# Optimization experiments

Measured on AMD Instinct MI355X. Metric: run time of the kernel, lower is better.

## Reference

```python
import math
import jax, jax.numpy as jnp
from jax import lax

D_MODEL = 1024
BATCH = 16
SEQ = 256
DEPTH = 2
DEC_BATCH = 4
DEC_SEQ = 2048
PAST_LEN = 256

GRID_W = 64
HEAD_DIM = 64
GQA_Q_HEADS = 8
GQA_KV_HEADS = 2
MLA_HEADS = 8
MLA_Q_RANK = 384
MLA_KV_RANK = 256
MLA_NOPE = 64
MLA_ROPE = 32
MLA_V = 64
HY_CH = 512
HY_ORDER = 2
HY_BANDS = 8
HY_EMB = 1 + 2 * HY_BANDS
HY_FFN = 64
HY_TARGET = 1e-2
HY_FAST_DECAY_PCT = 0.3
HY_SLOW_DECAY_PCT = 1.5
N_BRANCH = 3
BRANCH_W = 512
FFN_DIM = 2816
ROPE_THETA = 10000.0
Q_BLOCK = 128
EPS = 1e-6
MOD_CHUNKS = 6
SPLIT_SIZES = (GQA_Q_HEADS * HEAD_DIM, GQA_KV_HEADS * HEAD_DIM, GQA_KV_HEADS * HEAD_DIM,
               MLA_Q_RANK, MLA_KV_RANK, MLA_ROPE, 3 * HY_CH, N_BRANCH * D_MODEL)
IN_COLS = sum(SPLIT_SIZES)


def _split_points():
    pts, acc = [], 0
    for s in SPLIT_SIZES[:-1]:
        acc += s
        pts.append(acc)
    return pts


def rms_norm(x, g):
    xf = x.astype(jnp.float32)
    y = xf * lax.rsqrt(jnp.mean(xf * xf, axis=-1, keepdims=True) + EPS)
    return (y * g.astype(jnp.float32)).astype(x.dtype)


def grid_rope(L, rot_dim):
    rows = L // GRID_W
    row = jnp.repeat(jnp.arange(rows, dtype=jnp.float32), GRID_W)
    col = jnp.tile(jnp.arange(GRID_W, dtype=jnp.float32), rows)
    axis_dim = rot_dim // 2
    inv = ROPE_THETA ** (-jnp.arange(0, axis_dim, 2, dtype=jnp.float32) / axis_dim)
    ang = jnp.concatenate([row[:, None] * inv, col[:, None] * inv], axis=-1)
    return jnp.cos(ang), jnp.sin(ang)


def apply_rope(x, rope):
    cos, sin = rope
    shp = x.shape
    xr = x.astype(jnp.float32).reshape(shp[:-1] + (shp[-1] // 2, 2))
    x0, x1 = xr[..., 0], xr[..., 1]
    c = cos[:, None, :]
    s = sin[:, None, :]
    out = jnp.stack([x0 * c - x1 * s, x0 * s + x1 * c], axis=-1).reshape(shp)
    return out.astype(x.dtype)


def blocked_attention(q, k, v, scale):
    B, Lq, H, Dk = q.shape
    Hkv = k.shape[2]
    G = H // Hkv
    Dv = v.shape[-1]
    nb = Lq // Q_BLOCK
    qb = jnp.moveaxis(q.reshape(B, nb, Q_BLOCK, Hkv, G, Dk), 1, 0)

    def one_block(qblk):
        s = jnp.einsum("bqhgd,bkhd->bhgqk", qblk, k, preferred_element_type=jnp.float32) * scale
        p = jax.nn.softmax(s, axis=-1).astype(v.dtype)
        return jnp.einsum("bhgqk,bkhd->bqhgd", p, v)

    o = lax.map(one_block, qb)
    return jnp.moveaxis(o, 0, 1).reshape(B, Lq, H, Dv)


def dwconv3(x, w, b):
    xp = jnp.pad(x, ((0, 0), (1, 1), (0, 0)))
    return xp[:, :-2] * w[0] + xp[:, 1:-1] * w[1] + xp[:, 2:] * w[2] + b


def hyena_filters(L, w1, b1, w2, b2, w3, freq):
    f32 = jnp.float32
    t = jnp.arange(L, dtype=f32)
    tn = t / max(L - 1, 1)
    bands = jnp.linspace(1e-4, HY_BANDS - 1, HY_BANDS, dtype=f32)
    ang = (2.0 * math.pi / L) * t[:, None] * bands[None, :]
    z = jnp.concatenate([tn[:, None], jnp.cos(ang), -jnp.sin(ang)], axis=-1)
    freq = freq.astype(f32)
    h = jnp.sin(freq[0] * (z @ w1.astype(f32) + b1.astype(f32)))
    h = jnp.sin(freq[1] * (h @ w2.astype(f32) + b2.astype(f32)))
    h = (h @ w3.astype(f32)).reshape(L, 2, HY_ORDER, HY_CH)
    min_decay = math.log(HY_TARGET) / HY_FAST_DECAY_PCT
    max_decay = math.log(HY_TARGET) / HY_SLOW_DECAY_PCT
    deltas = jnp.abs(jnp.linspace(min_decay, max_decay, HY_CH, dtype=f32))
    window = jnp.exp(-tn[:, None] * deltas[None, :])
    h = h * window[:, None, None, :]
    fwd = h[:, 0]
    bwd = h[1:, 1]
    l1 = jnp.sum(jnp.abs(fwd), axis=0) + jnp.sum(jnp.abs(bwd), axis=0) + EPS
    fwd = fwd / l1
    bwd = bwd / l1
    kern = jnp.concatenate([fwd, jnp.zeros((1, HY_ORDER, HY_CH), f32), bwd[::-1]], axis=0)
    return jnp.fft.rfft(kern, axis=0)


def long_conv(u, kf):
    L = u.shape[1]
    uf = jnp.fft.rfft(u.astype(jnp.float32), n=2 * L, axis=1)
    return jnp.fft.irfft(uf * kf[None], n=2 * L, axis=1)[:, :L].astype(u.dtype)


def hyena_branch(hy_in, lp):
    L = hy_in.shape[1]
    u = dwconv3(hy_in, lp["hy_short_w"], lp["hy_short_b"])
    v, x1, x2 = jnp.split(u, 3, axis=-1)
    kf = hyena_filters(L, lp["hy_w1"], lp["hy_b1"], lp["hy_w2"], lp["hy_b2"], lp["hy_w3"], lp["hy_freq"])
    z = v
    for n, gate in enumerate((x1, x2)):
        z = gate * (long_conv(z, kf[:, n]) + lp["hy_bias"][n] * z)
    return z


def token_mixers(h, lp, ctx_cache, rope_a, rope_b):
    B, L, _ = h.shape
    proj = h @ lp["w_in"]
    q_a, k_a, v_a, cq, ckv, kpe, hy_in, gates = jnp.split(proj, _split_points(), axis=-1)
    q_a = rms_norm(q_a.reshape(B, L, GQA_Q_HEADS, HEAD_DIM), lp["gqa_q_norm"])
    k_a = rms_norm(k_a.reshape(B, L, GQA_KV_HEADS, HEAD_DIM), lp["gqa_k_norm"])
    v_a = v_a.reshape(B, L, GQA_KV_HEADS, HEAD_DIM)
    cq = rms_norm(cq, lp["mla_q_norm"])
    q_b = (cq @ lp["mla_w_uq"]).reshape(B, L, MLA_HEADS, MLA_NOPE + MLA_ROPE)
    q_nope, q_pe = q_b[..., :MLA_NOPE], q_b[..., MLA_NOPE:]
    ckv = rms_norm(ckv, lp["mla_kv_norm"])
    kpe = kpe[:, :, None, :]
    if ctx_cache is None:
        new_ctx = (k_a, v_a, ckv, kpe[:, :, 0])
        keys_a, vals_a, ckv_all, kpe_all = k_a, v_a, ckv, kpe
    else:
        new_ctx = None
        q_a = apply_rope(q_a, rope_a)
        q_pe = apply_rope(q_pe, rope_b)
        c_k, c_v, c_ckv, c_kpe = ctx_cache
        keys_a = jnp.concatenate([c_k, apply_rope(k_a, rope_a)], axis=1)
        vals_a = jnp.concatenate([c_v, v_a], axis=1)
        ckv_all = jnp.concatenate([c_ckv, ckv], axis=1)
        kpe_all = jnp.concatenate([c_kpe[:, :, None, :], apply_rope(kpe, rope_b)], axis=1)
    o_a = blocked_attention(q_a, keys_a, vals_a, HEAD_DIM ** -0.5).reshape(B, L, BRANCH_W)
    kv = (ckv_all @ lp["mla_w_ukv"]).reshape(B, -1, MLA_HEADS, MLA_NOPE + MLA_V)
    k_b = jnp.concatenate([kv[..., :MLA_NOPE], jnp.broadcast_to(kpe_all, kv.shape[:-1] + (MLA_ROPE,))], axis=-1)
    q_b = jnp.concatenate([q_nope, q_pe], axis=-1)
    o_b = blocked_attention(q_b, k_b, kv[..., MLA_NOPE:], (MLA_NOPE + MLA_ROPE) ** -0.5).reshape(B, L, BRANCH_W)
    o_c = hyena_branch(hy_in, lp)
    branches = jnp.einsum("nblc,ncd->nbld", jnp.stack([o_a, o_b, o_c]), lp["w_branch"])
    g = jax.nn.sigmoid(gates.reshape(B, L, N_BRANCH, D_MODEL))
    merged = jnp.einsum("blnd,nbld->bld", g, branches)
    return merged @ lp["w_out"], new_ctx


def conv_ffn(h, lp):
    u = dwconv3(h @ lp["ffn_up"], lp["ffn_conv_w"], lp["ffn_conv_b"])
    a, g = jnp.split(u, 2, axis=-1)
    return (jax.nn.silu(g) * a) @ lp["ffn_down"]


def trunk_layer(x, cond, lp, ctx_cache, rope_a, rope_b):
    mod = (jax.nn.silu(cond) @ lp["w_mod"] + lp["b_mod"])[:, None, :]
    sh1, sc1, g1, sh2, sc2, g2 = jnp.split(mod, MOD_CHUNKS, axis=-1)
    h = rms_norm(x, lp["norm1"]) * (1 + sc1) + sh1
    o, new_ctx = token_mixers(h, lp, ctx_cache, rope_a, rope_b)
    x = x + g1 * o
    h = rms_norm(x, lp["norm2"]) * (1 + sc2) + sh2
    x = x + g2 * conv_ffn(h, lp)
    return x, new_ctx


def setup_inputs(seed: int = 0) -> dict:
    key = jax.random.key(seed)
    keys = iter(jax.random.split(key, 48))
    f32 = jnp.float32
    D = D_MODEL

    def nrm(shape, scale):
        return jax.random.normal(next(keys), shape, f32) * scale

    def gain(shape):
        return 1.0 + nrm(shape, 0.05)

    return {
        "x_prompt": nrm((BATCH, SEQ, D), 1.0),
        "x_sample": nrm((DEC_BATCH, DEC_SEQ, D), 1.0),
        "cache_gqa_k": nrm((DEC_BATCH, DEPTH, PAST_LEN, GQA_KV_HEADS, HEAD_DIM), 1.0),
        "cache_gqa_v": nrm((DEC_BATCH, DEPTH, PAST_LEN, GQA_KV_HEADS, HEAD_DIM), 1.0),
        "cache_mla_ckv": nrm((DEC_BATCH, DEPTH, PAST_LEN, MLA_KV_RANK), 1.0),
        "cache_mla_kpe": nrm((DEC_BATCH, DEPTH, PAST_LEN, MLA_ROPE), 1.0),
        "c": nrm((DEC_BATCH, D), 1.0),
        "c_ctx": nrm((D,), 1.0),
        "w_mod": nrm((DEPTH, D, MOD_CHUNKS * D), 0.5 * D ** -0.5),
        "b_mod": nrm((DEPTH, MOD_CHUNKS * D), 0.01),
        "norm1": gain((DEPTH, D)),
        "norm2": gain((DEPTH, D)),
        "w_in": nrm((DEPTH, D, IN_COLS), D ** -0.5),
        "gqa_q_norm": gain((DEPTH, HEAD_DIM)),
        "gqa_k_norm": gain((DEPTH, HEAD_DIM)),
        "mla_q_norm": gain((DEPTH, MLA_Q_RANK)),
        "mla_kv_norm": gain((DEPTH, MLA_KV_RANK)),
        "mla_w_uq": nrm((DEPTH, MLA_Q_RANK, MLA_HEADS * (MLA_NOPE + MLA_ROPE)), MLA_Q_RANK ** -0.5),
        "mla_w_ukv": nrm((DEPTH, MLA_KV_RANK, MLA_HEADS * (MLA_NOPE + MLA_V)), MLA_KV_RANK ** -0.5),
        "hy_short_w": nrm((DEPTH, 3, 3 * HY_CH), 3 ** -0.5),
        "hy_short_b": nrm((DEPTH, 3 * HY_CH), 0.02),
        "hy_w1": nrm((DEPTH, HY_EMB, HY_FFN), HY_EMB ** -0.5),
        "hy_b1": nrm((DEPTH, HY_FFN), 0.1),
        "hy_w2": nrm((DEPTH, HY_FFN, HY_FFN), HY_FFN ** -0.5),
        "hy_b2": nrm((DEPTH, HY_FFN), 0.1),
        "hy_w3": nrm((DEPTH, HY_FFN, 2 * HY_ORDER * HY_CH), HY_FFN ** -0.5),
        "hy_freq": gain((DEPTH, 2, HY_FFN)),
        "hy_bias": nrm((DEPTH, HY_ORDER, HY_CH), 0.5),
        "w_branch": nrm((DEPTH, N_BRANCH, BRANCH_W, D), BRANCH_W ** -0.5),
        "w_out": nrm((DEPTH, D, D), D ** -0.5),
        "ffn_up": nrm((DEPTH, D, 2 * FFN_DIM), D ** -0.5),
        "ffn_conv_w": nrm((DEPTH, 3, 2 * FFN_DIM), 3 ** -0.5),
        "ffn_conv_b": nrm((DEPTH, 2 * FFN_DIM), 0.02),
        "ffn_down": nrm((DEPTH, FFN_DIM, D), FFN_DIM ** -0.5),
        "final_norm": gain((D,)),
    }


def reference(x_prompt, x_sample, cache_gqa_k, cache_gqa_v, cache_mla_ckv, cache_mla_kpe, c, c_ctx,
              w_mod, b_mod, norm1, norm2, w_in, gqa_q_norm, gqa_k_norm, mla_q_norm, mla_kv_norm,
              mla_w_uq, mla_w_ukv, hy_short_w, hy_short_b, hy_w1, hy_b1, hy_w2, hy_b2, hy_w3, hy_freq,
              hy_bias, w_branch, w_out, ffn_up, ffn_conv_w, ffn_conv_b, ffn_down, final_norm):
    L_lat = x_sample.shape[1]
    rope_a = grid_rope(L_lat, HEAD_DIM)
    rope_b = grid_rope(L_lat, MLA_ROPE)
    xp = x_prompt
# ... rest of the reference not shown
```

## Files before the change

kernel.hip:

```cpp
#include <hip/hip_runtime.h>
#include <hip/hip_cooperative_groups.h>
#include <cstdio>
#include <cstdint>
namespace cg = cooperative_groups;
namespace pg8 {
#define PG8_LAS __attribute__((address_space(3)))
typedef unsigned short bf16_t;
typedef short bf16x8 __attribute__((ext_vector_type(8)));
typedef float f32x4 __attribute__((ext_vector_type(4)));
typedef unsigned u32x4 __attribute__((ext_vector_type(4)));
constexpr int BM = 256, BK = 64, HALF = 128, HTB = HALF * BK * 2  , STAGE_BYTES = 8 * HTB, NXCD = 8, WGM = 8;

__host__ __device__ __forceinline__ int lds_byte(int r, int c) { const int st = (r >> 4) * 2 + (c >> 5), rr = r & 15, cc = c & 31, ob = rr * 64 + cc * 2; return st * 1024 + (ob ^ (((ob >> 9) & 1) << 5)); }
__host__ __device__ __forceinline__ void stage_rc(int b, int& R, int& C) { const int st = b / 1024, sb = b % 1024, swz = sb ^ (((sb >> 9) & 1) << 5); R = (st >> 1) * 16 + swz / 64; C = (st & 1) * 32 + (swz % 64) / 2; }
__host__ __device__ __forceinline__ int perm32(int rho) { const int n = rho >> 4, i = rho & 15; return 8 * (i >> 2) + 4 * n + (i & 3); }

struct Unit { int pm, pn; };
struct Gemm { const bf16_t* A; const bf16_t* Bt; int M, N, K, lda, ldb; };

struct StaticOrder {
    int nM, nN, nwg, G, c;
    __host__ __device__ void init(int M, int N, int G_, int c_) { nM = M / BM; nN = N / BM; nwg = nM * nN; G = G_; c = c_; }
    __host__ __device__ bool next(int i, Unit& u) const {
        const long L = (long)i * G + c; if (L >= nwg) return false;
        int wgid = (int)L; { const int q = nwg / NXCD, r = nwg % NXCD, xcd = wgid % NXCD, off = wgid / NXCD; wgid = (xcd < r ? xcd * (q + 1) : r * (q + 1) + (xcd - r) * q) + off; }
        const int nig = WGM * nN, gid = wgid / nig, fm = gid * WGM, gsz = (nM - fm) < WGM ? (nM - fm) : WGM;
        u.pm = fm + ((wgid % nig) % gsz); u.pn = (wgid % nig) / gsz; return true;
    }
    __device__ __forceinline__ void a_ready(const Unit&) const {}
    __device__ __forceinline__ void done(const Unit&) const {}
};

#ifndef GAS
#define GAS __attribute__((address_space(1)))
#endif
typedef float f32x2v __attribute__((ext_vector_type(2)));
typedef __bf16 bf16x2v __attribute__((ext_vector_type(2)));
__device__ __forceinline__ unsigned cvt_pk_bf16(float lo, float hi) { const f32x2v v = {lo, hi}; const bf16x2v b = __builtin_convertvector(v, bf16x2v); return __builtin_bit_cast(unsigned, b); }
__device__ __forceinline__ float sigm(float x) { return __builtin_amdgcn_rcpf(1.f + __expf(-x)); }
#define EPI_FOR _Pragma("unroll") for (int ai = 0; ai < 2; ++ai) _Pragma("unroll") for (int m = 0; m < 4; ++m) _Pragma("unroll") for (int bj = 0; bj < 2; ++bj)

template <int ACT  > struct EpiStore {
    static constexpr bool PERM = true, AFTER_DRAIN = false;
    bf16_t* O; int ld;
    __device__ __forceinline__ void operator()(const f32x4 (&acc)[2][2][4][2], const Unit& u, int wr, int wc, int fr, int fq) const {
        const int row0 = u.pm * BM + wr * 64 + fr, col0 = u.pn * BM + wc * 32 + 8 * fq;
        EPI_FOR { f32x4 v0 = acc[ai][bj][m][0], v1 = acc[ai][bj][m][1];
            if (ACT == 1) { v0 = (f32x4){sigm(v0[0]), sigm(v0[1]), sigm(v0[2]), sigm(v0[3])}; v1 = (f32x4){sigm(v1[0]), sigm(v1[1]), sigm(v1[2]), sigm(v1[3])}; }
            u32x4 w; w.x = cvt_pk_bf16(v0[0], v0[1]); w.y = cvt_pk_bf16(v0[2], v0[3]); w.z = cvt_pk_bf16(v1[0], v1[1]); w.w = cvt_pk_bf16(v1[2], v1[3]);
            *(GAS u32x4*)(O + (size_t)(row0 + ai * HALF + m * 16) * ld + col0 + bj * HALF) = w; }
    }
};
struct EpiSeg {
    static constexpr bool PERM = true, AFTER_DRAIN = false;
    bf16_t *QA, *KV, *CQ, *CKV, *HY;
    __device__ __forceinline__ void operator()(const f32x4 (&acc)[2][2][4][2], const Unit& u, int wr, int wc, int fr, int fq) const {
        bf16_t* base; int ld, coff; const int pn = u.pn;
        if (pn < 2) { base = QA; ld = 512; coff = 256 * pn; } else if (pn == 2) { base = KV; ld = 256; coff = 0; } else if (pn < 5) { base = CQ; ld = 512; coff = 256 * (pn - 3); }
        else if (pn == 5) { base = CKV; ld = 256; coff = 0; } else { base = HY; ld = 1536; coff = 256 * (pn - 6); }
        const int row0 = u.pm * BM + wr * 64 + fr, col0 = coff + wc * 32 + 8 * fq;
        EPI_FOR { const f32x4 v0 = acc[ai][bj][m][0], v1 = acc[ai][bj][m][1];
            u32x4 w; w.x = cvt_pk_bf16(v0[0], v0[1]); w.y = cvt_pk_bf16(v0[2], v0[3]); w.z = cvt_pk_bf16(v1[0], v1[1]); w.w = cvt_pk_bf16(v1[2], v1[3]);
            *(GAS u32x4*)(base + (size_t)(row0 + ai * HALF + m * 16) * ld + col0 + bj * HALF) = w; }
    }
};
struct EpiGate {
    static constexpr bool PERM = true, AFTER_DRAIN = false;
    bf16_t* S0;
    __device__ __forceinline__ void operator()(const f32x4 (&acc)[2][2][4][2], const Unit& u, int wr, int wc, int fr, int fq) const {
        const int n = u.pn >> 2; bf16_t* base = (bf16_t*)((unsigned char*)S0 + (size_t)n * (72u << 20) - (size_t)(n >> 1) * (48u << 20));
        const int row0 = u.pm * BM + wr * 64 + fr, col0 = (u.pn & 3) * BM + wc * 32 + 8 * fq;
        EPI_FOR { f32x4 v0 = acc[ai][bj][m][0], v1 = acc[ai][bj][m][1];
            v0 = (f32x4){sigm(v0[0]), sigm(v0[1]), sigm(v0[2]), sigm(v0[3])}; v1 = (f32x4){sigm(v1[0]), sigm(v1[1]), sigm(v1[2]), sigm(v1[3])};
            u32x4 w; w.x = cvt_pk_bf16(v0[0], v0[1]); w.y = cvt_pk_bf16(v0[2], v0[3]); w.z = cvt_pk_bf16(v1[0], v1[1]); w.w = cvt_pk_bf16(v1[2], v1[3]);
            *(GAS u32x4*)(base + (size_t)(row0 + ai * HALF + m * 16) * 1024 + col0 + bj * HALF) = w; }
    }
};
struct EpiMerge {
    static constexpr bool PERM = true, AFTER_DRAIN = false;
    const bf16_t* S; bf16_t* M; int MODE;
    __device__ __forceinline__ void operator()(const f32x4 (&acc)[2][2][4][2], const Unit& u, int wr, int wc, int fr, int fq) const {
        const int row0 = u.pm * BM + wr * 64 + fr, col0 = u.pn * BM + wc * 32 + 8 * fq;
        EPI_FOR { const size_t off = (size_t)(row0 + ai * HALF + m * 16) * 1024 + col0 + bj * HALF;
            const u32x4 sw = *(const GAS u32x4*)(S + off);
            f32x4 s0 = (f32x4){__uint_as_float(sw.x << 16), __uint_as_float(sw.x & 0xffff0000u), __uint_as_float(sw.y << 16), __uint_as_float(sw.y & 0xffff0000u)};
            f32x4 s1 = (f32x4){__uint_as_float(sw.z << 16), __uint_as_float(sw.z & 0xffff0000u), __uint_as_float(sw.w << 16), __uint_as_float(sw.w & 0xffff0000u)};
            f32x4 v0 = acc[ai][bj][m][0] * s0, v1 = acc[ai][bj][m][1] * s1;
            if (MODE >= 1) { const u32x4 mw = *(const GAS u32x4*)(M + off);
                v0 = v0 + (f32x4){__uint_as_float(mw.x << 16), __uint_as_float(mw.x & 0xffff0000u), __uint_as_float(mw.y << 16), __uint_as_float(mw.y & 0xffff0000u)};
                v1 = v1 + (f32x4){__uint_as_float(mw.z << 16), __uint_as_float(mw.z & 0xffff0000u), __uint_as_float(mw.w << 16), __uint_as_float(mw.w & 0xffff0000u)}; }
            u32x4 w; w.x = cvt_pk_bf16(v0[0], v0[1]); w.y = cvt_pk_bf16(v0[2], v0[3]); w.z = cvt_pk_bf16(v1[0], v1[1]); w.w = cvt_pk_bf16(v1[2], v1[3]); *(GAS u32x4*)(M + off) = w; }
    }
};
struct EpiResid {
    static constexpr bool PERM = true, AFTER_DRAIN = false;
    float* X; const float* gate;
    __device__ __forceinline__ void operator()(const f32x4 (&acc)[2][2][4][2], const Unit& u, int wr, int wc, int fr, int fq) const {
        const int row0 = u.pm * BM + wr * 64 + fr, col0 = u.pn * BM + wc * 32 + 8 * fq;
        const int mrow = (u.pm < 16) ? 0 : 1 + ((u.pm - 16) >> 3);
        const float* gp = gate + (size_t)mrow * 6144 + col0;
        f32x4 g[2][2];
#pragma unroll
        for (int bj = 0; bj < 2; ++bj) { g[bj][0] = *(const GAS f32x4*)(gp + bj * HALF); g[bj][1] = *(const GAS f32x4*)(gp + bj * HALF + 4); }
        EPI_FOR { float* xp = X + (size_t)(row0 + ai * HALF + m * 16) * 1024 + col0 + bj * HALF;
            const f32x4 x0 = *(const GAS f32x4*)xp, x1 = *(const GAS f32x4*)(xp + 4);
            *(GAS f32x4*)xp = x0 + g[bj][0] * acc[ai][bj][m][0]; *(GAS f32x4*)(xp + 4) = x1 + g[bj][1] * acc[ai][bj][m][1]; }
    }
};

template <class Epi, class Sched, bool ALIGN_EPI = false, bool SP2 = false>
__device__ __forceinline__ void gemm_phase(PG8_LAS unsigned char* lds, const Gemm g, const Sched& S, const Epi& E) {
    int tid_l = threadIdx.x; asm volatile("" : "+v"(tid_l));
    const int tid = tid_l, wid = __builtin_amdgcn_readfirstlane(tid >> 6), lane = tid & 63, wr = wid >> 2, wc = wid & 3, fr = lane & 15, fq = lane >> 4;
    const int K = g.K, nt = K / BK;
    unsigned voffA[2], voffB[2];
#pragma unroll
    for (int i = 0; i < 2; ++i) { int R, C; stage_rc(tid * 16 + i * 8192, R, C); const int Rb = Epi::PERM ? ((R & ~31) + perm32(R & 31)) : R;
        voffA[i] = (unsigned)(R * g.lda + C) * 2u; voffB[i] = (unsigned)(Rb * g.ldb + C) * 2u; }
    const size_t kstep = (size_t)(BK * 2);
    const size_t hstepA = (size_t)HALF * g.lda * 2, hstepB = (size_t)HALF * g.ldb * 2;
    const size_t tstepA = 2 * hstepA, tstepB = 2 * hstepB;
    const unsigned ldsw = (unsigned)wid * 1024u;
    const int aoff = lds_byte(wr * 64 + fr, fq * 8), boff = lds_byte(wc * 32 + fr, fq * 8);
#define PG8_SA(b, h) (((b) * 2 + (h)) * HTB)
#define PG8_SB(b, h) ((4 + (b) * 2 + (h)) * HTB)
#define PG8_STAGE(bufoff, gbase, voff) do { _Pragma("unroll") for (int _i = 0; _i < 2; ++_i) \
        __builtin_amdgcn_global_load_lds((const unsigned*)((const char*)(gbase) + (voff)[_i]), (PG8_LAS unsigned*)(lds + (bufoff) + ldsw + _i * 8192), 16, 0, 0); } while (0)
#define PG8_LDA(dst, b, h) do { _Pragma("unroll") for (int m = 0; m < 4; ++m) _Pragma("unroll") for (int k = 0; k < 2; ++k) dst[m][k] = *(const PG8_LAS bf16x8*)(lds + PG8_SA(b, h) + aoff + m * 2048 + k * 1024); } while (0)
#define PG8_LDB(dst, b, h) do { _Pragma("unroll") for (int n = 0; n < 2; ++n) _Pragma("unroll") for (int k = 0; k < 2; ++k) dst[n][k] = *(const PG8_LAS bf16x8*)(lds + PG8_SB(b, h) + boff + n * 2048 + k * 1024); } while (0)
#define PG8_MMA(ai, bj, At, Bt) do { __builtin_amdgcn_s_setprio(1); _Pragma("unroll") for (int m = 0; m < 4; ++m) _Pragma("unroll") for (int n = 0; n < 2; ++n) _Pragma("unroll") for (int k = 0; k < 2; ++k) \
        acc[ai][bj][m][n] = __builtin_amdgcn_mfma_f32_16x16x32_bf16(Bt[n][k], At[m][k], acc[ai][bj][m][n], 0, 0, 0); __builtin_amdgcn_s_setprio(0); } while (0)
#define PG8_WAIT_V(n) asm volatile("s_waitcnt vmcnt(" #n ")" ::: "memory")
#define PG8_WAIT_L(n) asm volatile("s_waitcnt lgkmcnt(" #n ")" ::: "memory")
#define PG8_BAR __builtin_amdgcn_s_barrier()
#define PG8_SCHED __builtin_amdgcn_sched_barrier(0)
    Unit cur, nxt; int ui = 0;
    if (!S.next(0, cur)) return;
    f32x4 acc[2][2][4][2];
#pragma unroll
    for (int a = 0; a < 2; ++a)
#pragma unroll
        for (int b = 0; b < 2; ++b)
#pragma unroll
            for (int m = 0; m < 4; ++m)
#pragma unroll
                for (int n = 0; n < 2; ++n) acc[a][b][m][n] = (f32x4){0.f, 0.f, 0.f, 0.f};
    bf16x8 At[4][2], B0[2][2], B1[2][2];
    const char* cA = (const char*)g.A + (size_t)cur.pm * tstepA; const char* cB = (const char*)g.Bt + (size_t)cur.pn * tstepB;
    S.a_ready(cur);
    if constexpr (SP2) {
        PG8_STAGE(PG8_SB(0, 0), cB, voffB); PG8_STAGE(PG8_SB(0, 1), cB + hstepB, voffB); PG8_STAGE(PG8_SA(0, 0), cA, voffA); PG8_STAGE(PG8_SA(0, 1), cA + hstepA, voffA);
        if (wr == 1) PG8_BAR;
        PG8_WAIT_V(2); PG8_BAR;
        PG8_STAGE(PG8_SB(1, 0), cB + kstep, voffB); PG8_STAGE(PG8_SA(1, 0), cA + kstep, voffA); PG8_STAGE(PG8_SB(1, 1), cB + hstepB + kstep, voffB);
        PG8_WAIT_V(6); PG8_BAR;
    } else {
        PG8_STAGE(PG8_SB(0, 0), cB, voffB); PG8_STAGE(PG8_SA(0, 0), cA, voffA); PG8_STAGE(PG8_SB(0, 1), cB + hstepB, voffB); PG8_STAGE(PG8_SA(0, 1), cA + hstepA, voffA);
        if (wr == 1) PG8_BAR;
        PG8_WAIT_V(4); PG8_BAR;
        PG8_STAGE(PG8_SB(1, 0), cB + kstep, voffB); PG8_STAGE(PG8_SA(1, 0), cA + kstep, voffA); PG8_STAGE(PG8_SB(1, 1), cB + hstepB + kstep, voffB);
        PG8_WAIT_V(6); PG8_BAR;
    }
    for (;;) {
        const bool has_next = S.next(ui + 1, nxt);
        const char* nA = has_next ? (const char*)g.A + (size_t)nxt.pm * tstepA : cA; const char* nB = has_next ? (const char*)g.Bt + (size_t)nxt.pn * tstepB : cB;
        for (int t = 0; t < nt; t += 2) {
            const bool last = (t == nt - 2);
            const char* a1 = cA + (size_t)(t + 1) * kstep;
            const char* a2 = last ? nA : cA + (size_t)(t + 2) * kstep; const char* b2 = last ? nB : cB + (size_t)(t + 2) * kstep;
            const char* a3 = a2 + kstep; const char* b3 = b2 + kstep;
            if (last && has_next) S.a_ready(nxt);
            if constexpr (SP2) {
            PG8_LDB(B0, 0, 0); PG8_LDB(B1, 0, 1); PG8_SCHED; PG8_LDA(At, 0, 0); PG8_STAGE(PG8_SA(1, 1), a1 + hstepA, voffA);
            PG8_WAIT_V(8); PG8_WAIT_L(0); PG8_BAR; PG8_MMA(0, 0, At, B0); PG8_MMA(0, 1, At, B1); PG8_BAR; PG8_SCHED;
            PG8_LDA(At, 0, 1); PG8_STAGE(PG8_SB(0, 0), b2, voffB); PG8_STAGE(PG8_SB(0, 1), b2 + hstepB, voffB); PG8_STAGE(PG8_SA(0, 0), a2, voffA);
            PG8_WAIT_V(8); PG8_WAIT_L(0); PG8_BAR; PG8_MMA(1, 0, At, B0); PG8_MMA(1, 1, At, B1); PG8_BAR; PG8_SCHED;
            PG8_LDB(B0, 1, 0); PG8_LDB(B1, 1, 1); PG8_SCHED; PG8_LDA(At, 1, 0); PG8_STAGE(PG8_SA(0, 1), a2 + hstepA, voffA);
            PG8_WAIT_V(8); PG8_WAIT_L(0); PG8_BAR; PG8_MMA(0, 0, At, B0); PG8_MMA(0, 1, At, B1); PG8_BAR; PG8_SCHED;
            PG8_LDA(At, 1, 1); PG8_STAGE(PG8_SB(1, 0), b3, voffB); PG8_STAGE(PG8_SB(1, 1), b3 + hstepB, voffB); PG8_STAGE(PG8_SA(1, 0), a3, voffA);
            PG8_WAIT_V(8); PG8_WAIT_L(0); PG8_BAR; PG8_MMA(1, 0, At, B0); PG8_MMA(1, 1, At, B1); PG8_BAR; PG8_SCHED;
            } else {
            PG8_LDB(B0, 0, 0); PG8_SCHED; PG8_LDA(At, 0, 0); PG8_STAGE(PG8_SA(1, 1), a1 + hstepA, voffA);
            PG8_WAIT_L(8); PG8_BAR; PG8_WAIT_L(0); PG8_MMA(0, 0, At, B0); PG8_BAR; PG8_SCHED;
            PG8_LDB(B1, 0, 1); PG8_STAGE(PG8_SB(0, 0), b2, voffB);
            PG8_BAR; PG8_WAIT_L(0); PG8_MMA(0, 1, At, B1); PG8_BAR;
            PG8_LDA(At, 0, 1); PG8_STAGE(PG8_SA(0, 0), a2, voffA);
            PG8_BAR; PG8_WAIT_L(0); PG8_MMA(1, 0, At, B0); PG8_BAR; PG8_SCHED;
            PG8_STAGE(PG8_SB(0, 1), b2 + hstepB, voffB);
            PG8_WAIT_V(6); PG8_BAR; PG8_MMA(1, 1, At, B1); PG8_BAR;
            PG8_LDB(B0, 1, 0); PG8_SCHED; PG8_LDA(At, 1, 0); PG8_STAGE(PG8_SA(0, 1), a2 + hstepA, voffA);
            PG8_WAIT_L(8); PG8_BAR; PG8_WAIT_L(0); PG8_MMA(0, 0, At, B0); PG8_BAR; PG8_SCHED;
            PG8_LDB(B1, 1, 1); PG8_STAGE(PG8_SB(1, 0), b3, voffB);
            PG8_BAR; PG8_WAIT_L(0); PG8_MMA(0, 1, At, B1); PG8_BAR;
            PG8_LDA(At, 1, 1); PG8_STAGE(PG8_SA(1, 0), a3, voffA);
            PG8_BAR; PG8_WAIT_L(0); PG8_MMA(1, 0, At, B0); PG8_BAR; PG8_SCHED;
            PG8_STAGE(PG8_SB(1, 1), b3 + hstepB, voffB);
            PG8_WAIT_V(6); PG8_BAR; PG8_MMA(1, 1, At, B1); PG8_BAR;
            }
// ... 412 lines not shown
#pragma unroll
    for (int i = 0; i < 16; ++i) { o0[i] = 0.f; o1[i] = 0.f; }
    float mrun = -__builtin_inff(), lrun = 0.f;
    v4u rk, rv, rp = (v4u){0u, 0u, 0u, 0u};
    const int ntile = nkeys >> 6;
#define ATT_LOAD(kt) do { const int key0 = (kt) * 64; rk = *(const GAS v4u*)(Kp + (size_t)(key0 + kkey) * kpitch + 8 * kch); rv = *(const GAS v4u*)(Vt + (size_t)kkey * vpitch + key0 + 8 * kch); \
        if (DK == 96 && tid < 256) rp = *(const GAS v4u*)(Kpe + (size_t)(key0 + pkey) * 32 + 8 * pch); } while (0)
#define ATT_WRITE(buf) do { *(LAS v4u*)(lds + (buf) * 13312 + kkey * 208 + kch * 16) = rk; \
        { LAS unsigned char* vw = lds + 26624 + (buf) * 9216 + kkey * 144 + (kch >> 1) * 32 + (kch & 1) * 8; *(LAS v2u*)vw = (v2u){rv.x, rv.y}; *(LAS v2u*)(vw + 16) = (v2u){rv.z, rv.w}; } \
        if (DK == 96 && tid < 256) *(LAS v4u*)(lds + (buf) * 13312 + pkey * 208 + 128 + pch * 16) = rp; } while (0)
    ATT_LOAD(0); ATT_WRITE(0); __syncthreads();
    for (int kt = 0; kt < ntile; ++kt) {
        const int buf = kt & 1;
        if (kt + 1 < ntile) ATT_LOAD(kt + 1);
        const LAS unsigned char* kb = lds + buf * 13312; const LAS unsigned char* vb = lds + 26624 + buf * 9216;
        f32x16 s0, s1;
#pragma unroll
        for (int i = 0; i < 16; ++i) { s0[i] = 0.f; s1[i] = 0.f; }
#pragma unroll
        for (int s = 0; s < NS; ++s) {
            const bf16x8 a0 = *(const LAS bf16x8*)(kb + r * 208 + (16 * s + 8 * h) * 2), a1 = *(const LAS bf16x8*)(kb + (32 + r) * 208 + (16 * s + 8 * h) * 2);
            s0 = __builtin_amdgcn_mfma_f32_32x32x16_bf16(a0, qf[s], s0, 0, 0, 0); s1 = __builtin_amdgcn_mfma_f32_32x32x16_bf16(a1, qf[s], s1, 0, 0, 0); }
        float mx = s0[0];
#pragma unroll
        for (int i = 1; i < 16; ++i) mx = fmaxf(mx, s0[i]);
#pragma unroll
        for (int i = 0; i < 16; ++i) mx = fmaxf(mx, s1[i]);
        mx = fmaxf(mx, __shfl_xor(mx, 32));
        const float mnew = fmaxf(mrun, mx), alpha = __builtin_amdgcn_exp2f((mrun - mnew) * sl2), nm = mnew * sl2;
        float sum = 0.f;
#pragma unroll
        for (int i = 0; i < 16; ++i) { s0[i] = __builtin_amdgcn_exp2f(s0[i] * sl2 - nm); s1[i] = __builtin_amdgcn_exp2f(s1[i] * sl2 - nm); sum += s0[i] + s1[i]; }
        lrun = lrun * alpha + sum; mrun = mnew;
#pragma unroll
        for (int i = 0; i < 16; ++i) { o0[i] *= alpha; o1[i] *= alpha; }
#pragma unroll
        for (int sub = 0; sub < 2; ++sub) {
#pragma unroll
            for (int s2 = 0; s2 < 2; ++s2) {
                const v4u pw = (sub == 0) ? (v4u){cvtpk(s0[8 * s2], s0[8 * s2 + 1]), cvtpk(s0[8 * s2 + 2], s0[8 * s2 + 3]), cvtpk(s0[8 * s2 + 4], s0[8 * s2 + 5]), cvtpk(s0[8 * s2 + 6], s0[8 * s2 + 7])}
                                          : (v4u){cvtpk(s1[8 * s2], s1[8 * s2 + 1]), cvtpk(s1[8 * s2 + 2], s1[8 * s2 + 3]), cvtpk(s1[8 * s2 + 4], s1[8 * s2 + 5]), cvtpk(s1[8 * s2 + 6], s1[8 * s2 + 7])};
                const bf16x8 pb = __builtin_bit_cast(bf16x8, pw);
                const int kofs = (32 * sub + 16 * s2 + 8 * h) * 2;
#pragma unroll
                for (int slab = 0; slab < 2; ++slab) {
                    const bf16x8 va = *(const LAS bf16x8*)(vb + (32 * slab + r) * 144 + kofs);
                    if (slab == 0) o0 = __builtin_amdgcn_mfma_f32_32x32x16_bf16(va, pb, o0, 0, 0, 0); else o1 = __builtin_amdgcn_mfma_f32_32x32x16_bf16(va, pb, o1, 0, 0, 0); } } }
        if (kt + 1 < ntile) ATT_WRITE(buf ^ 1);
        __syncthreads();
    }
#undef ATT_LOAD
#undef ATT_WRITE
    const float ltot = lrun + __shfl_xor(lrun, 32), inv = 1.f / ltot;
    bf16* orow = Op + (size_t)(wave * 32 + r) * opitch;
#pragma unroll
    for (int g4 = 0; g4 < 4; ++g4) {
        *(GAS v2u*)(orow + 8 * g4 + 4 * h) = (v2u){pk2(o0[4 * g4] * inv, o0[4 * g4 + 1] * inv), pk2(o0[4 * g4 + 2] * inv, o0[4 * g4 + 3] * inv)};
        *(GAS v2u*)(orow + 32 + 8 * g4 + 4 * h) = (v2u){pk2(o1[4 * g4] * inv, o1[4 * g4 + 1] * inv), pk2(o1[4 * g4 + 2] * inv, o1[4 * g4 + 3] * inv)}; }
}

template <bool LAT>
__device__ __forceinline__ void hyena_unit(const Args& a, int l, int c, LAS unsigned char* lds, int tid) {
    constexpr int L = LAT ? 2048 : 256, NB = LAT ? 4 : 16, NE = L / 16, NCH = L / 4, NW = LAT ? 8 : 4, ASH = LAT ? 2 : 4, MG = LAT ? 224 : 32  , UP = L + 2 * MG + 8  , GS = 514  ;
    asm volatile("" : "+v"(tid));
    const int lane = tid & 63, wave = tid >> 6, r = lane & 31, h = lane >> 5;
    const bf16* UT = (const bf16*)(a.ws + WS_UT) + (LAT ? UT_LAT : 0);
    GAS bf16* OC = (GAS bf16*)(a.ws + WS_OC);
    const float* HID = (const float*)(a.ws + WS_HID) + ((size_t)l * 2304 + (LAT ? 256 : 0)) * 64;
    LAS bf16* U = (LAS bf16*)lds; LAS bf16* X = (LAS bf16*)(lds + 20096); LAS float* FT = (LAS float*)(lds + 36480); LAS unsigned char* GC = lds + 69248;
    LAS float* W3 = (LAS float*)(lds + 135040); LAS float* RED = (LAS float*)(lds + 136064);
    for (int q = tid; q < NB * L / 8; q += 512) { const int b = q / (L / 8), off = (q % (L / 8)) * 8;
        *(LAS v4u*)(U + b * UP + MG + off) = *(const GAS v4u*)(UT + ((size_t)b * 1536 + c) * L + off);
        *(LAS v4u*)(X + b * L + off) = *(const GAS v4u*)(UT + ((size_t)b * 1536 + 512 + c) * L + off); }
    for (int q = tid; q < NB * 2 * MG / 8; q += 512) { const int b = q / (2 * MG / 8), o = q % (2 * MG / 8); const int off = (o < MG / 8) ? 8 * o : MG + L + 8 * (o - MG / 8);
        *(LAS v4u*)(U + b * UP + off) = (v4u){0u, 0u, 0u, 0u}; }
    if (tid < 256) { const int j = tid >> 2, k = tid & 3; W3[k * 64 + j] = a.in[25][((size_t)l * 64 + j) * 2048 + (k >> 1) * 1024 + (k & 1) * 512 + c]; }
    __syncthreads();
#if defined(PROBE_HY) && PROBE_HY == 1
    for (int rep = 0; rep < 2; ++rep)
#endif
    { const float dmin = -15.350567286626973f, dmax = -3.0701134573253945f;
      const float delta = fabsf(dmin + (float)c * ((dmax - dmin) / 511.f));
      float p0 = 0.f, p1 = 0.f;
      for (int t = tid; t < L; t += 512) {
          float s[4] = {0.f, 0.f, 0.f, 0.f};
#pragma unroll 4
          for (int j4 = 0; j4 < 16; ++j4) { const f32x4 hv = *(const GAS f32x4*)(HID + (size_t)t * 64 + 4 * j4);
#pragma unroll
              for (int k = 0; k < 4; ++k) s[k] += hv.x * W3[k * 64 + 4 * j4] + hv.y * W3[k * 64 + 4 * j4 + 1] + hv.z * W3[k * 64 + 4 * j4 + 2] + hv.w * W3[k * 64 + 4 * j4 + 3]; }
          const float win = __expf(-((float)t / (float)(L - 1)) * delta);
#pragma unroll
          for (int k = 0; k < 4; ++k) { s[k] *= win; FT[k * L + t] = s[k]; }
          p0 += fabsf(s[0]) + (t >= 1 ? fabsf(s[2]) : 0.f); p1 += fabsf(s[1]) + (t >= 1 ? fabsf(s[3]) : 0.f); }
      p0 = wave_sum(p0); p1 = wave_sum(p1);
      if (lane == 0) { RED[2 * wave] = p0; RED[2 * wave + 1] = p1; } }
    __syncthreads();
    const int col = 32 * wave + r, ca = col >> ASH, cbat = col & (NB - 1);
    const int a_lo = (32 * wave) >> ASH, a_hi = (32 * wave + 31) >> ASH;
    const int rowbase = LAT ? TCTX + cbat * 2048 : cbat * 256;
#pragma unroll 1
    for (int n = 0; n < 2; ++n) {
        float l1s = 0.f;
#pragma unroll
        for (int w = 0; w < 8; ++w) l1s += RED[2 * w + n];
        const float invl1 = 1.f / (l1s + EPSN);
#if defined(PROBE_HY) && PROBE_HY == 4
// ... 17 lines not shown
            const LAS unsigned char* ap = GC + ((xs0 & 7) * GS + (xs0 >> 3) - 2 * lam_lo) * 16;
            const LAS unsigned char* bp = (const LAS unsigned char*)(U + cbat * UP + MG + 8 * h) + 32 * (2 * ca - lam_lo);
            bf16x8 a0 = *(const LAS bf16x8*)ap, b0 = *(const LAS bf16x8*)bp, a1 = *(const LAS bf16x8*)(ap - 32), b1 = *(const LAS bf16x8*)(bp - 32);
            for (int lam = lam_lo; lam <= lam_hi; lam += 2) {
                const bool more = lam + 2 <= lam_hi;
                if (more) { ap -= 64; bp -= 64; }
                const bf16x8 na0 = *(const LAS bf16x8*)ap, na1 = *(const LAS bf16x8*)(ap - 32), nb0 = *(const LAS bf16x8*)bp, nb1 = *(const LAS bf16x8*)(bp - 32);
                acc = __builtin_amdgcn_mfma_f32_32x32x16_bf16(a0, b0, acc, 0, 0, 0);
                acc1 = __builtin_amdgcn_mfma_f32_32x32x16_bf16(a1, b1, acc1, 0, 0, 0);
                a0 = na0; a1 = na1; b0 = nb0; b1 = nb1;
            }
#pragma unroll
            for (int i = 0; i < 16; ++i) acc[i] += acc1[i];
        }
#if defined(PROBE_HY) && PROBE_HY == 3
        asm volatile("" :: "v"(acc[0]), "v"(acc[5]));
        }
#endif
        const float bias = a.in[27][((size_t)l * 2 + n) * 512 + c];
        float z[16];
        if (wave < NW) {
#pragma unroll
            for (int g4 = 0; g4 < 4; ++g4) { const int t0 = 32 * ca + 8 * g4 + 4 * h;
                const v2u uw = *(const LAS v2u*)(U + cbat * UP + MG + t0), xw = *(const LAS v2u*)(X + cbat * L + t0);
                const float uv[4] = {bflo(uw.x), bfhi(uw.x), bflo(uw.y), bfhi(uw.y)}, xv[4] = {bflo(xw.x), bfhi(xw.x), bflo(xw.y), bfhi(xw.y)};
#pragma unroll
                for (int k = 0; k < 4; ++k) z[4 * g4 + k] = xv[k] * (acc[4 * g4 + k] + bias * uv[k]); }
        }
        __syncthreads();
        if (n == 0) {
            if (wave < NW) {
#pragma unroll
                for (int g4 = 0; g4 < 4; ++g4) *(LAS v2u*)(U + cbat * UP + MG + 32 * ca + 8 * g4 + 4 * h) = (v2u){pk2(z[4 * g4], z[4 * g4 + 1]), pk2(z[4 * g4 + 2], z[4 * g4 + 3])}; }
            for (int q = tid; q < NB * L / 8; q += 512) { const int b = q / (L / 8), off = (q % (L / 8)) * 8;
                *(LAS v4u*)(X + b * L + off) = *(const GAS v4u*)(UT + ((size_t)b * 1536 + 1024 + c) * L + off); }
        } else if (wave < NW) {
#if defined(PROBE_HY) && PROBE_HY == 2
            for (int rep = 0; rep < 2; ++rep)
#endif
#pragma unroll
            for (int g4 = 0; g4 < 4; ++g4)
#pragma unroll
                for (int k = 0; k < 4; ++k) OC[(size_t)(rowbase + 32 * ca + 8 * g4 + 4 * h + k) * 512 + c] = (bf16)f2bf(z[4 * g4 + k]);
        }
    }
    __syncthreads();
}
#ifndef PHMASK
#define PHMASK 0x1fff
#endif
#define PH_ON(k) (((PHMASK) >> (k)) & 1)
#define L1_INV() do { asm volatile("s_waitcnt vmcnt(0)" ::: "memory"); __builtin_amdgcn_fence(__ATOMIC_ACQUIRE, "agent"); asm volatile("s_waitcnt vmcnt(0)" ::: "memory"); __syncthreads(); } while (0)
template <class T> __device__ __forceinline__ T* asglobal(T* p) { return (T*)(GAS T*)p; }
__global__ void __launch_bounds__(512, 2) mega_fwd(Args a) {
    extern __shared__ __attribute__((aligned(16))) unsigned char lds_raw[];
    LAS unsigned char* lds = (LAS unsigned char*)lds_raw;
    cg::grid_group grid = cg::this_grid();
    const int bid = blockIdx.x;
    using pg8::Gemm; using pg8::StaticOrder;
    const int ph_lo = a.ph_lo, ph_hi = a.ph_hi;
    volatile LAS unsigned* MISC = (volatile LAS unsigned*)(lds + LDS_BYTES - 64);
    if (threadIdx.x < 16) MISC[threadIdx.x] = 0u;
    __syncthreads();
    if (ph_hi > NPHASE) { __syncthreads(); grid.sync(); }
    XcdBarrier bar = xcd_barrier_post((unsigned*)(a.ws + WS_BAR + (size_t)a.li * BAR_REGION), MISC);
#pragma unroll 1
    for (int ph = ph_lo; ph < ph_hi; ++ph) {
        int tid = threadIdx.x; asm volatile("" : "+v"(tid));
// ... 29 lines not shown
                pg8::gemm_phase<pg8::EpiStore<0>, StaticOrder, true, true>(lds, g, S, E);
            }
        }
        else if (PH_ON(4) && sub == 4) {
            const bf16 *QA = (const bf16*)(ws + WS_QA), *QB = (const bf16*)(ws + WS_QB), *KA = (const bf16*)(ws + WS_KA), *VTA = (const bf16*)(ws + WS_VTA);
            const bf16 *KNB = (const bf16*)(ws + WS_KNB), *VTB = (const bf16*)(ws + WS_VTB), *KPE = (const bf16*)(ws + WS_KPEALL);
            bf16 *OA = (bf16*)(ws + WS_OA), *OB = (bf16*)(ws + WS_OB);
            const float slA = 0.125f * 1.4426950408889634f, slB = 0.10206207261596575f * 1.4426950408889634f;
            const int sel = a.pad;
            for (int it = bid; it < 1792; it += G) {
                { const bool is_hy = (it >= 512 && it < 1024) || it >= 1280; if ((sel == 1 && is_hy) || (sel == 2 && !is_hy)) continue; }
                if (it < 256 || (it >= 1024 && it < 1152)) {
                    const bool lat = it < 256; const int u = lat ? (G == 256 ? ((bid & 7) * 4 + (bid >> 6)) * 8 + ((bid >> 3) & 7) : it) : it - 1024;
                    const int b = lat ? u >> 6 : u >> 3, hh = lat ? (u >> 3) & 7 : u & 7, qb = lat ? u & 7 : 0;
                    const int row0 = lat ? TCTX + b * 2048 + qb * 256 : b * 256, key0 = lat ? TCTX + b * 2304 : b * 256;
                    attn_unit<96>(lds, tid, QB + (size_t)row0 * 768 + hh * 96, 768, KNB + (size_t)key0 * 512 + hh * 64, 512, KPE + (size_t)key0 * 32, VTB + (size_t)(hh * 64) * NKEYROWS + key0, NKEYROWS,
                                  lat ? 2304 : 256, OB + (size_t)row0 * 512 + hh * 64, 512, slB, lat, qb * 256);
                } else if (it < 512 || (it >= 1152 && it < 1280)) {
                    const bool lat = it < 512; const int u = lat ? (G == 256 ? ((bid & 7) * 4 + (bid >> 6)) * 8 + ((bid >> 3) & 7) : it - 256) : it - 1152;
                    const int b = lat ? u >> 6 : u >> 3, hh = lat ? (u >> 3) & 7 : u & 7, qb = lat ? u & 7 : 0, kvh = hh >> 2;
                    const int row0 = lat ? TCTX + b * 2048 + qb * 256 : b * 256, nk = lat ? 2304 : 256;
                    const size_t kbase = lat ? (size_t)KA_LAT + (size_t)(b * 2 + kvh) * 2304 * 64 : (size_t)(b * 2 + kvh) * 256 * 64;
                    attn_unit<64>(lds, tid, QA + (size_t)row0 * 512 + hh * 64, 512, KA + kbase, 64, nullptr, VTA + kbase, nk, nk, OA + (size_t)row0 * 512 + hh * 64, 512, slA, false, 0);
                } else if (it < 1024) { hyena_unit<true>(a, l, it - 512, lds, tid); }
                else { hyena_unit<false>(a, l, it - 1280, lds, tid); }
            }
        }
        else if (PH_ON(5) && sub == 5) {
            static_assert(WS_S1 == WS_S0 + 72 * MiB && WS_S2 == WS_S0 + 96 * MiB, "gate buffer arithmetic");
            bf16 *S0 = (bf16*)(ws + WS_S0), *MBF = (bf16*)(ws + WS_MBF);
            { Gemm g{(const bf16*)(ws + WS_HBF), (const bf16*)(ws + WS_WG), TT, 3072, 1024, 1024, 1024}; StaticOrder S; S.init(TT, 3072, G, bid);
              pg8::EpiGate E{S0}; pg8::gemm_phase<pg8::EpiGate, StaticOrder, true, true>(lds, g, S, E); }
            xcd_barrier(bar);
#pragma unroll 1
            for (int n = 0; n < 3; ++n) {
                Gemm g{(const bf16*)(ws + WS_OA) + (size_t)n * TT * 512, (const bf16*)(ws + WS_WB) + (size_t)n * 1024 * 512, TT, 1024, 512, 512, 512}; StaticOrder S; S.init(TT, 1024, G, bid);
                pg8::EpiMerge E{(const bf16*)(ws + WS_S0 + (size_t)n * (72u << 20) - (size_t)(n >> 1) * (48u << 20)), MBF, n}; pg8::gemm_phase<pg8::EpiMerge, StaticOrder, true, true>(lds, g, S, E);
            }
        }
        else if (PH_ON(6) && sub == 6) {
            Gemm g{(const bf16*)(ws + WS_MBF), (const bf16*)(ws + WS_WO), TT, 1024, 1024, 1024, 1024}; StaticOrder S; S.init(TT, 1024, G, bid);
            pg8::EpiResid E{a.out, mod + 2048}; pg8::gemm_phase<pg8::EpiResid, StaticOrder, true, true>(lds, g, S, E);
        }
        else if (PH_ON(7) && sub == 7) { norm_phase(a, l, 1, false, gw, NGW, lane); }
        else if (PH_ON(8) && sub == 8) {
            Gemm g{(const bf16*)(ws + WS_HBF), (const bf16*)(ws + WS_WUP), TT, 5632, 1024, 1024, 1024}; StaticOrder S; S.init(TT, 5632, G, bid);
            pg8::EpiStore<0> E{(bf16*)(ws + WS_U), 5632}; pg8::gemm_phase<pg8::EpiStore<0>, StaticOrder, true, true>(lds, g, S, E);
        }
        else if (PH_ON(9) && sub == 9) { ffnconv_phase(a, l, gt, NGT); }
        else if (PH_ON(10) && sub == 10) {
            Gemm g{(const bf16*)(ws + WS_ACT), (const bf16*)(ws + WS_WDN), TT, 1024, 2816, 2816, 2816}; StaticOrder S; S.init(TT, 1024, G, bid);
            pg8::EpiResid E{a.out, mod + 5120}; pg8::gemm_phase<pg8::EpiResid, StaticOrder, true, true>(lds, g, S, E);
        }
#ifdef EXTRA_SYNCS
        for (int q = 0; q < EXTRA_SYNCS; ++q) { __syncthreads(); grid.sync(); }
#endif
        if (ph + 1 < ph_hi) xcd_barrier(bar);
    }
}

extern "C" void kernel_launch(void* const* d_in, const int* in_sizes, int n_in, void* d_out, int out_size, void* d_ws, size_t ws_size, hipStream_t stream) {
    static int grid = 0;
    if (grid == 0) {
        if (n_in != 35 || ws_size < WS_END) { fprintf(stderr, "kernel_launch: unexpected n_in %d / ws %zu\n", n_in, ws_size); grid = -1; return; }
        int dev = 0, cus = 0, per_cu = 0;
        if (hipGetDevice(&dev) != hipSuccess || hipDeviceGetAttribute(&cus, hipDeviceAttributeMultiprocessorCount, dev) != hipSuccess) { grid = -1; return; }
        if (hipFuncSetAttribute((const void*)mega_fwd, hipFuncAttributeMaxDynamicSharedMemorySize, LDS_BYTES) != hipSuccess) { fprintf(stderr, "kernel_launch: hipFuncSetAttribute failed\n"); grid = -1; return; }
        if (hipOccupancyMaxActiveBlocksPerMultiprocessor(&per_cu, (const void*)mega_fwd, 512, LDS_BYTES) != hipSuccess || per_cu < 1) { fprintf(stderr, "kernel_launch: occupancy query says %d\n", per_cu); per_cu = 1; }
        (void)hipGetLastError();
        grid = cus;
    }
// ... 31 lines not shown
```

Measured before the change: 2.114 ms.

## Batch branch-merge GEMMs into one pipelined phase, skip rescale, prefetch Hyena input

The three sequential per-branch merge GEMMs are folded into one gemm_phase through a BatchOrder scheduler. Each work unit now carries a group index, so the next branch's tiles are prefetched while the current one finishes, and the loop's per-phase pipeline drain and refill go away. The flash-attention loop skips rescaling the output accumulators when no lane's running max changed, and the Hyena unit loads its third input early into registers instead of re-reading global memory later. These add register pressure and a wave-uniform branch, and BatchOrder assumes each block owns exactly one tile per branch (G equals the tile count).

```diff
diff --git a/kernel.hip b/kernel.hip
--- a/kernel.hip
+++ b/kernel.hip
@@ -15,8 +15,8 @@
 __host__ __device__ __forceinline__ void stage_rc(int b, int& R, int& C) { const int st = b / 1024, sb = b % 1024, swz = sb ^ (((sb >> 9) & 1) << 5); R = (st >> 1) * 16 + swz / 64; C = (st & 1) * 32 + (swz % 64) / 2; }
 __host__ __device__ __forceinline__ int perm32(int rho) { const int n = rho >> 4, i = rho & 15; return 8 * (i >> 2) + 4 * n + (i & 3); }
 
-struct Unit { int pm, pn; };
-struct Gemm { const bf16_t* A; const bf16_t* Bt; int M, N, K, lda, ldb; };
+struct Unit { int pm, pn, gi; };
+struct Gemm { const bf16_t* A; const bf16_t* Bt; int M, N, K, lda, ldb; size_t gsA, gsB; };
 
 struct StaticOrder {
     int nM, nN, nwg, G, c;
@@ -25,11 +25,15 @@
         const long L = (long)i * G + c; if (L >= nwg) return false;
         int wgid = (int)L; { const int q = nwg / NXCD, r = nwg % NXCD, xcd = wgid % NXCD, off = wgid / NXCD; wgid = (xcd < r ? xcd * (q + 1) : r * (q + 1) + (xcd - r) * q) + off; }
         const int nig = WGM * nN, gid = wgid / nig, fm = gid * WGM, gsz = (nM - fm) < WGM ? (nM - fm) : WGM;
-        u.pm = fm + ((wgid % nig) % gsz); u.pn = (wgid % nig) / gsz; return true;
+        u.pm = fm + ((wgid % nig) % gsz); u.pn = (wgid % nig) / gsz; u.gi = 0; return true;
     }
     __device__ __forceinline__ void a_ready(const Unit&) const {}
     __device__ __forceinline__ void done(const Unit&) const {}
 };
+template <int NB> struct BatchOrder : StaticOrder {
+    __host__ __device__ bool next(int i, Unit& u) const { if (i >= NB) return false; if (!StaticOrder::next(0, u)) return false; u.gi = i; return true; }
+};
+
 
 #ifndef GAS
 #define GAS __attribute__((address_space(1)))
@@ -78,9 +82,10 @@
 };
 struct EpiMerge {
     static constexpr bool PERM = true, AFTER_DRAIN = false;
-    const bf16_t* S; bf16_t* M; int MODE;
+    const bf16_t* S0; bf16_t* M;
     __device__ __forceinline__ void operator()(const f32x4 (&acc)[2][2][4][2], const Unit& u, int wr, int wc, int fr, int fq) const {
         const int row0 = u.pm * BM + wr * 64 + fr, col0 = u.pn * BM + wc * 32 + 8 * fq;
+        const int MODE = u.gi; const bf16_t* S = (const bf16_t*)((const unsigned char*)S0 + (size_t)u.gi * (72u << 20) - (size_t)(u.gi >> 1) * (48u << 20));
         EPI_FOR { const size_t off = (size_t)(row0 + ai * HALF + m * 16) * 1024 + col0 + bj * HALF;
             const u32x4 sw = *(const GAS u32x4*)(S + off);
             f32x4 s0 = (f32x4){__uint_as_float(sw.x << 16), __uint_as_float(sw.x & 0xffff0000u), __uint_as_float(sw.y << 16), __uint_as_float(sw.y & 0xffff0000u)};
@@ -146,7 +151,7 @@
 #pragma unroll
                 for (int n = 0; n < 2; ++n) acc[a][b][m][n] = (f32x4){0.f, 0.f, 0.f, 0.f};
     bf16x8 At[4][2], B0[2][2], B1[2][2];
-    const char* cA = (const char*)g.A + (size_t)cur.pm * tstepA; const char* cB = (const char*)g.Bt + (size_t)cur.pn * tstepB;
+    const char* cA = (const char*)g.A + (size_t)cur.gi * g.gsA + (size_t)cur.pm * tstepA; const char* cB = (const char*)g.Bt + (size_t)cur.gi * g.gsB + (size_t)cur.pn * tstepB;
     S.a_ready(cur);
     if constexpr (SP2) {
         PG8_STAGE(PG8_SB(0, 0), cB, voffB); PG8_STAGE(PG8_SB(0, 1), cB + hstepB, voffB); PG8_STAGE(PG8_SA(0, 0), cA, voffA); PG8_STAGE(PG8_SA(0, 1), cA + hstepA, voffA);
@@ -163,7 +168,7 @@
     }
     for (;;) {
         const bool has_next = S.next(ui + 1, nxt);
-        const char* nA = has_next ? (const char*)g.A + (size_t)nxt.pm * tstepA : cA; const char* nB = has_next ? (const char*)g.Bt + (size_t)nxt.pn * tstepB : cB;
+        const char* nA = has_next ? (const char*)g.A + (size_t)nxt.gi * g.gsA + (size_t)nxt.pm * tstepA : cA; const char* nB = has_next ? (const char*)g.Bt + (size_t)nxt.gi * g.gsB + (size_t)nxt.pn * tstepB : cB;
         for (int t = 0; t < nt; t += 2) {
             const bool last = (t == nt - 2);
             const char* a1 = cA + (size_t)(t + 1) * kstep;
@@ -642,8 +647,9 @@
 #pragma unroll
         for (int i = 0; i < 16; ++i) { s0[i] = __builtin_amdgcn_exp2f(s0[i] * sl2 - nm); s1[i] = __builtin_amdgcn_exp2f(s1[i] * sl2 - nm); sum += s0[i] + s1[i]; }
         lrun = lrun * alpha + sum; mrun = mnew;
-#pragma unroll
-        for (int i = 0; i < 16; ++i) { o0[i] *= alpha; o1[i] *= alpha; }
+        if (__builtin_amdgcn_ballot_w64(alpha != 1.f)) {
+#pragma unroll
+            for (int i = 0; i < 16; ++i) { o0[i] *= alpha; o1[i] *= alpha; } }
 #pragma unroll
         for (int sub = 0; sub < 2; ++sub) {
 #pragma unroll
@@ -679,9 +685,13 @@
     const float* HID = (const float*)(a.ws + WS_HID) + ((size_t)l * 2304 + (LAT ? 256 : 0)) * 64;
     LAS bf16* U = (LAS bf16*)lds; LAS bf16* X = (LAS bf16*)(lds + 20096); LAS float* FT = (LAS float*)(lds + 36480); LAS unsigned char* GC = lds + 69248;
     LAS float* W3 = (LAS float*)(lds + 135040); LAS float* RED = (LAS float*)(lds + 136064);
-    for (int q = tid; q < NB * L / 8; q += 512) { const int b = q / (L / 8), off = (q % (L / 8)) * 8;
-        *(LAS v4u*)(U + b * UP + MG + off) = *(const GAS v4u*)(UT + ((size_t)b * 1536 + c) * L + off);
-        *(LAS v4u*)(X + b * L + off) = *(const GAS v4u*)(UT + ((size_t)b * 1536 + 512 + c) * L + off); }
+    constexpr int NQ = NB * L / 8 / 512;
+    v4u x2r[NQ];
+#pragma unroll
+    for (int i = 0; i < NQ; ++i) { const int q = tid + 512 * i, b = q / (L / 8), off = (q % (L / 8)) * 8;
+        const v4u uv = *(const GAS v4u*)(UT + ((size_t)b * 1536 + c) * L + off), xv = *(const GAS v4u*)(UT + ((size_t)b * 1536 + 512 + c) * L + off);
+        x2r[i] = *(const GAS v4u*)(UT + ((size_t)b * 1536 + 1024 + c) * L + off);
+        *(LAS v4u*)(U + b * UP + MG + off) = uv; *(LAS v4u*)(X + b * L + off) = xv; }
     for (int q = tid; q < NB * 2 * MG / 8; q += 512) { const int b = q / (2 * MG / 8), o = q % (2 * MG / 8); const int off = (o < MG / 8) ? 8 * o : MG + L + 8 * (o - MG / 8);
         *(LAS v4u*)(U + b * UP + off) = (v4u){0u, 0u, 0u, 0u}; }
     if (tid < 256) { const int j = tid >> 2, k = tid & 3; W3[k * 64 + j] = a.in[25][((size_t)l * 64 + j) * 2048 + (k >> 1) * 1024 + (k & 1) * 512 + c]; }
@@ -765,8 +775,8 @@
             if (wave < NW) {
 #pragma unroll
                 for (int g4 = 0; g4 < 4; ++g4) *(LAS v2u*)(U + cbat * UP + MG + 32 * ca + 8 * g4 + 4 * h) = (v2u){pk2(z[4 * g4], z[4 * g4 + 1]), pk2(z[4 * g4 + 2], z[4 * g4 + 3])}; }
-            for (int q = tid; q < NB * L / 8; q += 512) { const int b = q / (L / 8), off = (q % (L / 8)) * 8;
-                *(LAS v4u*)(X + b * L + off) = *(const GAS v4u*)(UT + ((size_t)b * 1536 + 1024 + c) * L + off); }
+#pragma unroll
+            for (int i = 0; i < NQ; ++i) { const int q = tid + 512 * i, b = q / (L / 8), off = (q % (L / 8)) * 8; *(LAS v4u*)(X + b * L + off) = x2r[i]; }
         } else if (wave < NW) {
 #if defined(PROBE_HY) && PROBE_HY == 2
             for (int rep = 0; rep < 2; ++rep)
@@ -862,11 +872,9 @@
             { Gemm g{(const bf16*)(ws + WS_HBF), (const bf16*)(ws + WS_WG), TT, 3072, 1024, 1024, 1024}; StaticOrder S; S.init(TT, 3072, G, bid);
               pg8::EpiGate E{S0}; pg8::gemm_phase<pg8::EpiGate, StaticOrder, true, true>(lds, g, S, E); }
             xcd_barrier(bar);
-#pragma unroll 1
-            for (int n = 0; n < 3; ++n) {
-                Gemm g{(const bf16*)(ws + WS_OA) + (size_t)n * TT * 512, (const bf16*)(ws + WS_WB) + (size_t)n * 1024 * 512, TT, 1024, 512, 512, 512}; StaticOrder S; S.init(TT, 1024, G, bid);
-                pg8::EpiMerge E{(const bf16*)(ws + WS_S0 + (size_t)n * (72u << 20) - (size_t)(n >> 1) * (48u << 20)), MBF, n}; pg8::gemm_phase<pg8::EpiMerge, StaticOrder, true, true>(lds, g, S, E);
-            }
+            { Gemm g{(const bf16*)(ws + WS_OA), (const bf16*)(ws + WS_WB), TT, 1024, 512, 512, 512, (size_t)TT * 512 * 2, (size_t)1024 * 512 * 2};
+              pg8::BatchOrder<3> S; S.init(TT, 1024, G, bid);
+              pg8::EpiMerge E{S0, MBF}; pg8::gemm_phase<pg8::EpiMerge, pg8::BatchOrder<3>, true, true>(lds, g, S, E); }
         }
         else if (PH_ON(6) && sub == 6) {
             Gemm g{(const bf16*)(ws + WS_MBF), (const bf16*)(ws + WS_WO), TT, 1024, 1024, 1024, 1024}; StaticOrder S; S.init(TT, 1024, G, bid);
```

Result: no change. 2.087 ms (-1.3%).
